# Performance work log

Measured on AMD Instinct MI355X. Metric: run time of the kernel, lower is better.

The kernel has to match this reference:

```python
"""Hybrid diffusion / flow-matching backbone: DEPTH layers over latent tokens with an un-noised context prefix.

Inputs:
  x      (BATCH, SEQ, D_MODEL)      noisy latent tokens (flattened grid, row = t // GRID_W, col = t % GRID_W)
  c      (BATCH, D_MODEL)           per-sample conditioning vector (timestep + pooled condition)
  ctx    (BATCH, CTX_LEN, D_MODEL)  context tokens (no grid, no positions)
  c_ctx  (D_MODEL,)                 learned constant modulation vector for context tokens
  plus per-layer parameters stacked over layers.
Output: latent stream (BATCH, SEQ, D_MODEL).

Even layers: windowed GQA with sink logits + 2-D axial rotary (latent queries also read all context keys)
  in parallel with a short gated depthwise convolution, one combined in-projection, one out-projection.
Odd layers: multi-scale centred pooling mixer in parallel with grouped 2-D Fourier mixing.
Every layer: sandwich RMSNorm + adaLN shift/scale/gate, followed by a gated ConvFFN.
"""
import jax, jax.numpy as jnp
from jax import lax

D_MODEL = 1024
BATCH = 8
SEQ = 2048
DEPTH = 4

GRID_W = 64
CTX_LEN = 256
EPS = 1e-6
N_Q_HEADS = 8
N_KV_HEADS = 2
HEAD_DIM = 64
WINDOW = 128
BLOCK = 128
ROPE_BASE = 10000.0
SCONV_DIM = 512
SCONV_WIDTH = 3
POOL_DIM = 512
N_POOL_GROUPS = 4
POOL_GROUP = POOL_DIM // N_POOL_GROUPS
POOL_WINDOWS = (2, 4, 8, 16)
FFT_DIM = 512
N_FFT_GROUPS = 4
FFT_GROUP = FFT_DIM // N_FFT_GROUPS
D_FF = 2816
FFN_CONV_WIDTH = 3

Q_DIM = N_Q_HEADS * HEAD_DIM
KV_DIM = N_KV_HEADS * HEAD_DIM
ATT_IN = Q_DIM + 2 * KV_DIM + 3 * SCONV_DIM
EVEN_SPLITS = (Q_DIM, Q_DIM + KV_DIM, Q_DIM + 2 * KV_DIM, Q_DIM + 2 * KV_DIM + SCONV_DIM, Q_DIM + 2 * KV_DIM + 2 * SCONV_DIM)
MIX_OUT_EVEN = Q_DIM + SCONV_DIM
MIX_IN_ODD = POOL_DIM + FFT_DIM
N_EVEN = (DEPTH + 1) // 2
N_ODD = DEPTH // 2


def rmsnorm(x, g):
    xf = x.astype(jnp.float32)
    y = xf * lax.rsqrt(jnp.mean(xf * xf, axis=-1, keepdims=True) + EPS)
    return (y * g.astype(jnp.float32)).astype(x.dtype)


def dwconv_centred(u, w):
    k = w.shape[0]
    half = k // 2
    t = u.shape[1]
    up = jnp.pad(u, ((0, 0), (half, k - 1 - half), (0, 0)))
    return sum(up[:, j:j + t] * w[j] for j in range(k))


def _rotate(x, ang):
    f = ang.shape[-1]
    cos = jnp.cos(ang)[:, None, :].astype(x.dtype)
    sin = jnp.sin(ang)[:, None, :].astype(x.dtype)
    x1, x2 = x[..., :f], x[..., f:]
    return jnp.concatenate([x1 * cos - x2 * sin, x2 * cos + x1 * sin], axis=-1)


def rope_2d(x, row, col):
    half = HEAD_DIM // 2
    nf = half // 2
    inv = ROPE_BASE ** (-jnp.arange(nf, dtype=jnp.float32) / nf)
    ang_r = row.astype(jnp.float32)[:, None] * inv
    ang_c = col.astype(jnp.float32)[:, None] * inv
    return jnp.concatenate([_rotate(x[..., :half], ang_r), _rotate(x[..., half:], ang_c)], axis=-1)


def sink_softmax(logits, sink_b):
    m = jnp.maximum(jnp.max(logits, axis=-1, keepdims=True), sink_b)
    e = jnp.exp(logits - m)
    return e / (jnp.sum(e, axis=-1, keepdims=True) + jnp.exp(sink_b - m))


def window_attention(q, k, v, kc, vc, sink):
    b, s = q.shape[:2]
    nb = s // BLOCK
    g = N_Q_HEADS // N_KV_HEADS
    scale = HEAD_DIM ** -0.5
    qb = q.reshape(b, nb, BLOCK, N_KV_HEADS, g, HEAD_DIM)

    def band(t):
        tp = jnp.pad(t, ((0, 0), (BLOCK, BLOCK), (0, 0), (0, 0))).reshape(b, nb + 2, BLOCK, N_KV_HEADS, HEAD_DIM)
        return jnp.concatenate([tp[:, :-2], tp[:, 1:-1], tp[:, 2:]], axis=2)

    kb, vb = band(k), band(v)
    s_win = jnp.einsum('bnqhgd,bnkhd->bnhgqk', qb, kb).astype(jnp.float32) * scale
    qpos = jnp.arange(nb)[:, None] * BLOCK + jnp.arange(BLOCK)[None, :]
    kpos = jnp.arange(nb)[:, None] * BLOCK - BLOCK + jnp.arange(3 * BLOCK)[None, :]
    valid = (jnp.abs(qpos[:, :, None] - kpos[:, None, :]) <= WINDOW) & (kpos[:, None, :] >= 0) & (kpos[:, None, :] < s)
    s_win = jnp.where(valid[None, :, None, None, :, :], s_win, -jnp.inf)
    s_ctx = jnp.einsum('bnqhgd,blhd->bnhgql', qb, kc).astype(jnp.float32) * scale
    sink_b = sink.astype(jnp.float32).reshape(1, 1, N_KV_HEADS, g, 1, 1)
    p = sink_softmax(jnp.concatenate([s_win, s_ctx], axis=-1), sink_b).astype(v.dtype)
    o = (jnp.einsum('bnhgqk,bnkhd->bnqhgd', p[..., :3 * BLOCK], vb)
         + jnp.einsum('bnhgql,blhd->bnqhgd', p[..., 3 * BLOCK:], vc))
    return o.reshape(b, s, Q_DIM)


def context_attention(q, k, v, sink):
    b, l = q.shape[:2]
    g = N_Q_HEADS // N_KV_HEADS
    qg = q.reshape(b, l, N_KV_HEADS, g, HEAD_DIM)
    s = jnp.einsum('blhgd,bmhd->bhglm', qg, k).astype(jnp.float32) * (HEAD_DIM ** -0.5)
    sink_b = sink.astype(jnp.float32).reshape(1, N_KV_HEADS, g, 1, 1)
    p = sink_softmax(s, sink_b).astype(v.dtype)
    o = jnp.einsum('bhglm,bmhd->blhgd', p, v)
    return o.reshape(b, l, Q_DIM)


def even_mixer(hx, hc, w_in, sink, conv_w, w_out, row, col, ctx_out):
    b, s = hx.shape[:2]
    l = hc.shape[1]
    qx, kx, vx, bx, cx, zx = jnp.split(hx @ w_in, EVEN_SPLITS, axis=-1)
    qx = rope_2d(qx.reshape(b, s, N_Q_HEADS, HEAD_DIM), row, col)
    kx = rope_2d(kx.reshape(b, s, N_KV_HEADS, HEAD_DIM), row, col)
    vx = vx.reshape(b, s, N_KV_HEADS, HEAD_DIM)
    if ctx_out:
        qc, kc, vc, bc, cc, zc = jnp.split(hc @ w_in, EVEN_SPLITS, axis=-1)
    else:
        kc, vc = jnp.split(hc @ w_in[:, Q_DIM:Q_DIM + 2 * KV_DIM], 2, axis=-1)
    kc = kc.reshape(b, l, N_KV_HEADS, HEAD_DIM)
    vc = vc.reshape(b, l, N_KV_HEADS, HEAD_DIM)
    ax = window_attention(qx, kx, vx, kc, vc, sink)
    sx = bx * dwconv_centred(cx * zx, conv_w)
    yx = jnp.concatenate([ax, sx], axis=-1) @ w_out
    if not ctx_out:
        return yx, None
    ac = context_attention(qc.reshape(b, l, N_Q_HEADS, HEAD_DIM), kc, vc, sink)
    s_c = bc * dwconv_centred(cc * zc, conv_w)
    yc = jnp.concatenate([ac, s_c], axis=-1) @ w_out
    return yx, yc


def pool_mix(u, w_grp, scale):
    b, t = u.shape[:2]
    uf = u.astype(jnp.float32)
    cs = jnp.pad(jnp.cumsum(uf, axis=1), ((0, 0), (1, 0), (0, 0)))
    pos = jnp.arange(t)
    outs = []
    for gi, w in enumerate(POOL_WINDOWS):
        lo = jnp.clip(pos - w // 2, 0, t)
        hi = jnp.clip(pos + w - w // 2, 0, t)
        sl = slice(gi * POOL_GROUP, (gi + 1) * POOL_GROUP)
        seg = cs[:, :, sl]
        mean = (seg[:, hi] - seg[:, lo]) / (hi - lo).astype(jnp.float32)[:, None]
        outs.append(mean - uf[:, :, sl])
    p = jnp.stack(outs, axis=2).astype(u.dtype)
    y = jnp.einsum('btgc,gcd->btgd', p, w_grp).reshape(b, t, POOL_DIM)
    return y * scale


def fourier_mix(u):
    b, t = u.shape[:2]
    ug = u.astype(jnp.float32).reshape(b, t, N_FFT_GROUPS, FFT_GROUP)
    f = jnp.fft.fftn(ug, axes=(1, 3), norm='ortho').real
    return f.reshape(b, t, FFT_DIM).astype(u.dtype)


def odd_mixer(h, w_in, w_grp, scale, w_out):
    u = h @ w_in
    y = jnp.concatenate([pool_mix(u[..., :POOL_DIM], w_grp, scale), fourier_mix(u[..., POOL_DIM:])], axis=-1)
    return y @ w_out


def conv_ffn(h, w_up, conv_w, w_down):
    gate, val = jnp.split(h @ w_up, 2, axis=-1)
    return (jax.nn.silu(dwconv_centred(gate, conv_w)) * val) @ w_down


def setup_inputs(seed: int = 0) -> dict:
    key = jax.random.key(seed)
    ks = jax.random.split(key, 18)

    def nrm(k, shape, s):
        return jax.random.normal(k, shape, jnp.float32) * s

    return {
        'x': nrm(ks[0], (BATCH, SEQ, D_MODEL), 1.0),
        'c': nrm(ks[1], (BATCH, D_MODEL), 1.0),
        'ctx': nrm(ks[2], (BATCH, CTX_LEN, D_MODEL), 1.0),
        'c_ctx': nrm(ks[3], (D_MODEL,), 1.0),
        'mod_w': nrm(ks[4], (DEPTH, D_MODEL, 6 * D_MODEL), 0.5 * D_MODEL ** -0.5),
        'mod_b': nrm(ks[5], (DEPTH, 6 * D_MODEL), 0.01),
        'norm_g': 1.0 + nrm(ks[6], (DEPTH, 4, D_MODEL), 0.05),
        'att_w_in': nrm(ks[7], (N_EVEN, D_MODEL, ATT_IN), D_MODEL ** -0.5),
        'att_sink': nrm(ks[8], (N_EVEN, N_Q_HEADS), 0.5),
        'sconv_w': nrm(ks[9], (N_EVEN, SCONV_WIDTH, SCONV_DIM), SCONV_WIDTH ** -0.5),
        'att_w_out': nrm(ks[10], (N_EVEN, MIX_OUT_EVEN, D_MODEL), MIX_OUT_EVEN ** -0.5),
        'mix_w_in': nrm(ks[11], (N_ODD, D_MODEL, MIX_IN_ODD), D_MODEL ** -0.5),
        'pool_w_grp': nrm(ks[12], (N_ODD, N_POOL_GROUPS, POOL_GROUP, POOL_GROUP), POOL_GROUP ** -0.5),
        'pool_scale': 1.0 + nrm(ks[13], (N_ODD, POOL_DIM), 0.1),
        'mix_w_out': nrm(ks[14], (N_ODD, MIX_IN_ODD, D_MODEL), MIX_IN_ODD ** -0.5),
        'ffn_w_up': nrm(ks[15], (DEPTH, D_MODEL, 2 * D_FF), D_MODEL ** -0.5),
        'ffn_conv': nrm(ks[16], (DEPTH, FFN_CONV_WIDTH, D_FF), FFN_CONV_WIDTH ** -0.5),
        'ffn_w_down': nrm(ks[17], (DEPTH, D_FF, D_MODEL), D_FF ** -0.5),
    }


def reference(x, c, ctx, c_ctx, mod_w, mod_b, norm_g, att_w_in, att_sink, sconv_w, att_w_out,
              mix_w_in, pool_w_grp, pool_scale, mix_w_out, ffn_w_up, ffn_conv, ffn_w_down):
    s = x.shape[1]
    rows = s // GRID_W
    row = jnp.repeat(jnp.arange(rows), GRID_W)
    col = jnp.tile(jnp.arange(GRID_W), rows)
    silu_c = jax.nn.silu(c)
    silu_cc = jax.nn.silu(c_ctx)
    hctx = ctx
    for i in range(DEPTH):
        even = i % 2 == 0
        ctx_live = any(j % 2 == 0 for j in range(i + 1, DEPTH))
        gains = norm_g[i]
        mod_x = (silu_c @ mod_w[i] + mod_b[i])[:, None, :]
        sh1, sc1, g1, sh2, sc2, g2 = jnp.split(mod_x, 6, axis=-1)
        hx = rmsnorm(x, gains[0]) * (1.0 + sc1) + sh1
        if even or ctx_live:
            mod_c = silu_cc @ mod_w[i] + mod_b[i]
            csh1, csc1, cg1, csh2, csc2, cg2 = jnp.split(mod_c, 6, axis=-1)
            hc = rmsnorm(hctx, gains[0]) * (1.0 + csc1) + csh1
        if even:
            e = i // 2
            yx, yc = even_mixer(hx, hc, att_w_in[e], att_sink[e], sconv_w[e], att_w_out[e], row, col, ctx_live)
        else:
            o = i // 2
            yx = odd_mixer(hx, mix_w_in[o], pool_w_grp[o], pool_scale[o], mix_w_out[o])
            yc = odd_mixer(hc, mix_w_in[o], pool_w_grp[o], pool_scale[o], mix_w_out[o]) if ctx_live else None
        x = x + g1 * rmsnorm(yx, gains[1])
        hx2 = rmsnorm(x, gains[2]) * (1.0 + sc2) + sh2
        x = x + g2 * rmsnorm(conv_ffn(hx2, ffn_w_up[i], ffn_conv[i], ffn_w_down[i]), gains[3])
        if ctx_live:
            hctx = hctx + cg1 * rmsnorm(yc, gains[1])
            hc2 = rmsnorm(hctx, gains[2]) * (1.0 + csc2) + csh2
            hctx = hctx + cg2 * rmsnorm(conv_ffn(hc2, ffn_w_up[i], ffn_conv[i], ffn_w_down[i]), gains[3])
    return x
```

## Files before the change

kernel.hip:

```cpp
#include <hip/hip_runtime.h>
#include <cstdio>
#include <cstdint>

#ifndef MK_PER_PHASE
#define MK_PER_PHASE 0
#endif

#ifndef PROBE_CLASS
#define PROBE_CLASS 0
#endif
#define PROBE_REPS 3
#define GAS __attribute__((address_space(1)))
#define LAS __attribute__((address_space(3)))
typedef unsigned short bf16_t;
typedef short bf16x8 __attribute__((ext_vector_type(8)));
typedef float f32x4 __attribute__((ext_vector_type(4)));
typedef float f32x16 __attribute__((ext_vector_type(16)));
typedef unsigned u32x4 __attribute__((ext_vector_type(4)));
typedef unsigned u32x2 __attribute__((ext_vector_type(2)));
typedef GAS unsigned gu32;
#define RLX_AGENT __ATOMIC_RELAXED, __HIP_MEMORY_SCOPE_AGENT
#define LDS_WAIT() asm volatile("s_waitcnt lgkmcnt(0)" ::: "memory")
#define VM_WAIT() asm volatile("s_waitcnt vmcnt(0)" ::: "memory")

constexpr int DM = 1024, NBATCH = 8, SEQ = 2048, CTXL = 256, DEPTH = 4;
constexpr int MX = NBATCH * SEQ, MC = NBATCH * CTXL, MT = MX + MC;
constexpr int ATT_IN = 2304, DFF = 2816, NUP = 2 * DFF, KMO = 1536;
constexpr float EPS = 1e-6f;
constexpr float QSCALE = 0.125f * 1.4426950408889634f;
constexpr float LOG2E = 1.4426950408889634f;
constexpr int NWAVES = 8, NTHR = 512;

constexpr size_t MiB = 1u << 20;
constexpr size_t WS_CTL = 0, CTL_ZERO_BYTES = 1 * MiB;
constexpr size_t WS_MODX = 1 * MiB, WS_MODC = WS_MODX + (size_t)4 * 8 * 6144 * 4;
constexpr size_t WS_TAB = 2 * MiB;
constexpr size_t WS_WIN = 4 * MiB, SZ_WIN = (size_t)ATT_IN * DM * 2;
constexpr size_t WS_WOUT = 13 * MiB, SZ_WOUT = (size_t)DM * DM * 2;
constexpr size_t WS_WMI = 17 * MiB, SZ_WMI = (size_t)1536 * DM * 2;
constexpr size_t WS_WMO = 23 * MiB, SZ_WMO = (size_t)DM * KMO * 2;
constexpr size_t WS_WUP = 29 * MiB, SZ_WUP = (size_t)NUP * DM * 2;
constexpr size_t WS_WDN = 73 * MiB, SZ_WDN = (size_t)DM * DFF * 2;
constexpr size_t WS_FMAT = 96 * MiB;
constexpr size_t WS_FC = 112 * MiB;
constexpr size_t WS_HCTX = 113 * MiB;
constexpr size_t WS_HX = 122 * MiB;
constexpr size_t WS_Y = 158 * MiB;
constexpr size_t WS_BIG = 194 * MiB;
constexpr size_t WS_UPOOL = WS_BIG, WS_VT = WS_BIG + 20 * MiB, WS_VTC = WS_BIG + 52 * MiB;
constexpr size_t WS_MIX = 293 * MiB;
constexpr size_t WS_SIDE = 348 * MiB;
constexpr size_t WS_END = 368 * MiB;
constexpr int CW_BAR = 4096;
constexpr int SL_OUT = 4, SL_DN = 6;

constexpr int RING_BYTES = 131072, LDSCTL_OFF = RING_BYTES, MISC_OFF = LDSCTL_OFF + 320, LDS_BYTES = 147456;
constexpr int LDS_COSTAB = 122880;

__device__ __forceinline__ unsigned cvt_pk_bf16(float lo, float hi) { unsigned r; asm("v_cvt_pk_bf16_f32 %0, %1, %2" : "=v"(r) : "v"(lo), "v"(hi)); return r; }
__device__ __forceinline__ float bf_lo(unsigned w) { return __uint_as_float(w << 16); }
__device__ __forceinline__ float bf_hi(unsigned w) { return __uint_as_float(w & 0xffff0000u); }
__device__ __forceinline__ float wave_sum(float v) {
#pragma unroll
    for (int o = 1; o < 64; o <<= 1) v += __shfl_xor(v, o);
    return v;
}
__device__ __forceinline__ float silu_f(float x) { return x * __builtin_amdgcn_rcpf(1.0f + __builtin_amdgcn_exp2f(-x * LOG2E)); }

#define XB_TMO      128
#define XB_XCNT(j)  (256  + 64 * (j))
#define XB_XSUB(j)  (1280 + 64 * (j))
#define XB_XGEN(j)  (2304 + 64 * (j))
#define XB_TOP      3328
#define XB_TOPGEN   3392
#define XCD_BAR_WORDS 3456
#define XB_SPIN_CAP (1u << 18)
__device__ __forceinline__ unsigned xb_ld(unsigned* p)              { return __hip_atomic_load(p, __ATOMIC_RELAXED, __HIP_MEMORY_SCOPE_AGENT); }
__device__ __forceinline__ unsigned xb_add(unsigned* p, unsigned v) { return __hip_atomic_fetch_add(p, v, __ATOMIC_RELAXED, __HIP_MEMORY_SCOPE_AGENT); }
__device__ __forceinline__ unsigned xb_xcc_id() { return (unsigned)__builtin_amdgcn_s_getreg((3 << 11) | 20) & 0xFu; }
#define XB_SPIN(cond, bar) do { unsigned _sp = 0; while (cond) { __builtin_amdgcn_s_sleep(1); \
    if ((++_sp & 255u) == 0u) { if (xb_ld(&(bar)[XB_TMO])) break; if (_sp > XB_SPIN_CAP) { atomicAdd(&(bar)[XB_TMO], 1u); break; } } } } while (0)
struct XcdBarrier { unsigned* bar; unsigned x; volatile LAS unsigned* st; };
__device__ __forceinline__ XcdBarrier xcd_barrier_post(unsigned* bar, volatile LAS unsigned* st) {
    XcdBarrier b; b.bar = bar; b.x = xb_xcc_id(); b.st = st;
    if (threadIdx.x == 0) (void)xb_add(&bar[XB_XCNT(b.x)], 1u);
    return b;
}
__device__ __forceinline__ void xcd_barrier_complete(unsigned* bar, unsigned x, unsigned& nloc, unsigned& nx) {
    const unsigned G = gridDim.x * gridDim.y * gridDim.z;
    unsigned sum, cnt, mine, sp = 0u;
    for (;;) {
        sum = 0u; cnt = 0u; mine = 0u;
#pragma unroll
        for (unsigned j = 0; j < 16; ++j) { const unsigned c = xb_ld(&bar[XB_XCNT(j)]); sum += c; cnt += (c > 0u) ? 1u : 0u; mine = (j == x) ? c : mine; }
        if (sum == G) break;
        __builtin_amdgcn_s_sleep(1);
        if ((++sp & 255u) == 0u) { if (xb_ld(&bar[XB_TMO])) break; if (sp > XB_SPIN_CAP) { atomicAdd(&bar[XB_TMO], 1u); break; } }
    }
    nloc = mine > 0u ? mine : 1u; nx = cnt > 0u ? cnt : 1u;
}
__device__ __forceinline__ void xcd_barrier(const XcdBarrier& b) {
    asm volatile("s_waitcnt vmcnt(0)" ::: "memory");
    __syncthreads();
    if (threadIdx.x == 0) {
        unsigned* bar = b.bar; asm volatile("" : "+s"(bar));
        __builtin_amdgcn_s_waitcnt(0);
        unsigned nloc = b.st[0], nx = b.st[1];
        if (nloc == 0u) { xcd_barrier_complete(bar, b.x, nloc, nx); b.st[0] = nloc; b.st[1] = nx; }
        const unsigned old = xb_add(&bar[XB_XSUB(b.x)], 1u);
        const unsigned gen = old / nloc;
        if (old + 1u == (gen + 1u) * nloc) {
            __builtin_amdgcn_fence(__ATOMIC_RELEASE, "agent");
            asm volatile("s_waitcnt vmcnt(0)" ::: "memory");
            const unsigned og = xb_add(&bar[XB_TOP], 1u);
            const unsigned tg = og / nx;
            if (og + 1u == (tg + 1u) * nx) xb_add(&bar[XB_TOPGEN], 1u);
            else XB_SPIN(xb_ld(&bar[XB_TOPGEN]) == tg, bar);
            __builtin_amdgcn_fence(__ATOMIC_ACQUIRE, "agent");
            xb_add(&bar[XB_XGEN(b.x)], 1u);
            asm volatile("s_waitcnt vmcnt(0)" ::: "memory");
        } else {
            XB_SPIN(xb_ld(&bar[XB_XGEN(b.x)]) == gen, bar);
            __builtin_amdgcn_fence(__ATOMIC_ACQUIRE, "agent");
            asm volatile("s_waitcnt vmcnt(0)" ::: "memory");
        }
    }
    __syncthreads();
}

// ... 265 lines not shown
    const float* cv = a.in[1]; const float* cc = a.in[3]; const float* mw = a.in[4] + (size_t)l * DM * 6144; const float* mb = a.in[5] + l * 6144;
    LAS float* sv = (LAS float*)lds; LAS float* red = (LAS float*)(lds + 40960);
    for (int i = tid; i < 9 * DM; i += NTHR) { const int r = i >> 10, k = i & 1023; const float v = r < 8 ? cv[r * DM + k] : cc[k]; sv[i] = v / (1.0f + __expf(-v)); }
    __syncthreads();
    const int col4 = tid % 24, kg = tid / 24;
    if (kg < 21) {
        f32x4 acc[9];
#pragma unroll
        for (int r = 0; r < 9; ++r) acc[r] = (f32x4){0.f, 0.f, 0.f, 0.f};
#pragma unroll 7
        for (int k = kg; k < DM; k += 21) {
            const f32x4 w = *(const f32x4*)(mw + (size_t)k * 6144 + n0 + 4 * col4);
#pragma unroll
            for (int r = 0; r < 9; ++r) acc[r] += w * sv[r * DM + k];
        }
#pragma unroll
        for (int r = 0; r < 9; ++r)
#pragma unroll
            for (int e = 0; e < 4; ++e) red[(kg * 9 + r) * 96 + 4 * col4 + e] = acc[r][e];
    }
    __syncthreads();
    float* modx = (float*)(a.ws + WS_MODX); float* modc = (float*)(a.ws + WS_MODC);
    for (int idx = tid; idx < 9 * 96; idx += NTHR) {
        const int r = idx / 96, n = idx % 96; float s = mb[n0 + n];
        for (int g = 0; g < 21; ++g) s += red[(g * 9 + r) * 96 + n];
        if (r < 8) modx[((size_t)(l * 8 + r)) * 6144 + n0 + n] = s; else modc[(size_t)l * 6144 + n0 + n] = s;
    }
    __syncthreads();
}

__device__ __forceinline__ void fold_in_item(LAS unsigned char* lds, const Args& a, int item, int tid) {
    const int o = item >> 6, g = (item >> 4) & 3, kc = item & 15;
    const float* W = a.in[11] + (size_t)o * DM * DM; bf16_t* WMI = (bf16_t*)(a.ws + WS_WMI + o * SZ_WMI);
    LAS float* Wl = (LAS float*)lds; const LAS float* tab = (const LAS float*)(lds + LDS_COSTAB);
    LAS float* tc = (LAS float*)(lds + 64 * 129 * 4); LAS float* ts = tc + 128;
    if (tid < 128) { tc[tid] = tab[16 * tid]; ts[tid] = tab[(16 * tid - 512) & 2047]; }
    {   f32x4 t[4];
#pragma unroll
        for (int i = 0; i < 4; ++i) { const int idx = tid + NTHR * i, kk = idx >> 5, j4 = idx & 31; t[i] = *(const f32x4*)(W + (size_t)(64 * kc + kk) * DM + 512 + 128 * g + 4 * j4); }
#pragma unroll
        for (int i = 0; i < 4; ++i) { const int idx = tid + NTHR * i, kk = idx >> 5, j4 = idx & 31; LAS float* w = Wl + kk * 129 + 4 * j4; w[0] = t[i][0]; w[1] = t[i][1]; w[2] = t[i][2]; w[3] = t[i][3]; } }
    __syncthreads();
    const int lane = tid & 63, wv = tid >> 6, i32 = lane & 31, hi = lane >> 5, kh = wv >> 2, jb = wv & 3, jp = 32 * jb + i32;
    f32x16 dc, ds;
#pragma unroll
    for (int r = 0; r < 16; ++r) { dc[r] = 0.f; ds[r] = 0.f; }
    const LAS float* arow = Wl + (32 * kh + i32) * 129 + hi;
#pragma unroll 8
    for (int st = 0; st < 64; ++st) {
        const float av = arow[2 * st]; const int ph = ((2 * st + hi) * jp) & 127;
        dc = __builtin_amdgcn_mfma_f32_32x32x2f32(av, tc[ph], dc, 0, 0, 0);
        ds = __builtin_amdgcn_mfma_f32_32x32x2f32(av, ts[ph], ds, 0, 0, 0);
    }
    bf16_t* oc = WMI + (size_t)(512 + 128 * g + jp) * DM + 64 * kc + 32 * kh + 4 * hi; bf16_t* os = oc + (size_t)512 * DM;
#pragma unroll
    for (int q = 0; q < 4; ++q) {
        u32x2 wc, ws_; wc.x = cvt_pk_bf16(dc[4 * q], dc[4 * q + 1]); wc.y = cvt_pk_bf16(dc[4 * q + 2], dc[4 * q + 3]); ws_.x = cvt_pk_bf16(ds[4 * q], ds[4 * q + 1]); ws_.y = cvt_pk_bf16(ds[4 * q + 2], ds[4 * q + 3]);
        *(u32x2*)(oc + 8 * q) = wc; *(u32x2*)(os + 8 * q) = ws_;
    }
    __syncthreads();
}
__device__ __forceinline__ void fold_out_item(LAS unsigned char* lds, const Args& a, int item, int tid) {
    const int o = item >> 6, g = (item >> 4) & 3, nc = item & 15;
    const float* WG = a.in[12] + (size_t)(o * 4 + g) * 128 * 128; const float* SC = a.in[13] + o * 512 + 128 * g; const float* WO = a.in[14] + (size_t)o * DM * DM + (size_t)(128 * g) * DM + 64 * nc;
    bf16_t* WMO = (bf16_t*)(a.ws + WS_WMO + o * SZ_WMO);
    LAS float* Wg = (LAS float*)lds; LAS float* Wo = (LAS float*)(lds + 66560);
    {   f32x4 t[8], u[4];
#pragma unroll
        for (int i = 0; i < 8; ++i) t[i] = *(const f32x4*)(WG + 4 * (tid + NTHR * i));
#pragma unroll
        for (int i = 0; i < 4; ++i) { const int idx = tid + NTHR * i, d = idx >> 4, n4 = idx & 15; u[i] = *(const f32x4*)(WO + (size_t)d * DM + 4 * n4) * SC[d]; }
#pragma unroll
        for (int i = 0; i < 8; ++i) { const int idx = 4 * (tid + NTHR * i), c = idx >> 7, d = idx & 127; LAS float* w = Wg + c * 129 + d; w[0] = t[i][0]; w[1] = t[i][1]; w[2] = t[i][2]; w[3] = t[i][3]; }
#pragma unroll
        for (int i = 0; i < 4; ++i) { const int idx = tid + NTHR * i, d = idx >> 4, n4 = idx & 15; LAS float* w = Wo + d * 65 + 4 * n4; w[0] = u[i][0]; w[1] = u[i][1]; w[2] = u[i][2]; w[3] = u[i][3]; } }
    __syncthreads();
    const int lane = tid & 63, wv = tid >> 6, i32 = lane & 31, hi = lane >> 5, cb = wv & 3, nb = wv >> 2;
    f32x16 dd;
#pragma unroll
    for (int r = 0; r < 16; ++r) dd[r] = 0.f;
    const LAS float* arow = Wg + (32 * cb + i32) * 129 + hi; const LAS float* bcol = Wo + hi * 65 + 32 * nb + i32;
#pragma unroll 8
    for (int st = 0; st < 64; ++st) dd = __builtin_amdgcn_mfma_f32_32x32x2f32(arow[2 * st], bcol[2 * st * 65], dd, 0, 0, 0);
    bf16_t* op = WMO + (size_t)(64 * nc + 32 * nb + i32) * KMO + 128 * g + 32 * cb + 4 * hi;
#pragma unroll
    for (int q = 0; q < 4; ++q) { u32x2 w; w.x = cvt_pk_bf16(dd[4 * q], dd[4 * q + 1]); w.y = cvt_pk_bf16(dd[4 * q + 2], dd[4 * q + 3]); *(u32x2*)(op + 8 * q) = w; }
    __syncthreads();
}

struct TrDesc { const float* src; bf16_t* dst; bf16_t* dst2; int ldn, ldk; };
__device__ __forceinline__ TrDesc tr_decode(const Args& a, int l, int it) {
    constexpr int I_WIN = 16 * 72, I_WOUT = 16 * 32, I_WMI = 16 * 16, I_WMO = 8 * 32, I_WUP = 16 * 176;
    const bool even = (l & 1) == 0; const int eo = l >> 1;
    const int n1 = even ? I_WIN : I_WMI, n2 = even ? I_WOUT : I_WMO;
    TrDesc d; d.dst2 = nullptr; int r = it;
    if (r < n1) {
        if (even) { const int kb = r / 72, nb = r % 72; d.src = a.in[7] + (size_t)eo * DM * ATT_IN + (size_t)(64 * kb) * ATT_IN + 32 * nb; d.ldn = ATT_IN; d.dst = (bf16_t*)(a.ws + WS_WIN + eo * SZ_WIN) + (size_t)(32 * nb) * DM + 64 * kb; d.ldk = DM; }
        else { const int kb = r / 16, nb = r % 16; d.src = a.in[11] + (size_t)eo * DM * DM + (size_t)(64 * kb) * DM + 32 * nb; d.ldn = DM; d.dst = (bf16_t*)(a.ws + WS_WMI + eo * SZ_WMI) + (size_t)(32 * nb) * DM + 64 * kb; d.ldk = DM; }
        return d; }
    r -= n1;
    if (r < n2) {
        const int kb = r / 32, nb = r % 32;
        if (even) { d.src = a.in[10] + (size_t)eo * DM * DM + (size_t)(64 * kb) * DM + 32 * nb; d.ldn = DM; d.dst = (bf16_t*)(a.ws + WS_WOUT + eo * SZ_WOUT) + (size_t)(32 * nb) * DM + 64 * kb; d.ldk = DM; }
        else { d.src = a.in[14] + (size_t)eo * DM * DM + (size_t)(512 + 64 * kb) * DM + 32 * nb; d.ldn = DM; d.dst = (bf16_t*)(a.ws + WS_WMO + eo * SZ_WMO) + (size_t)(32 * nb) * KMO + 512 + 64 * kb; d.dst2 = d.dst + 512; d.ldk = KMO; }
        return d; }
    r -= n2;
    if (r < I_WUP) { const int kb = r / 176, nb = r % 176, j = nb >> 3, sub = nb & 7; const int scol = sub < 4 ? 128 * j + 32 * sub : DFF + 128 * j + 32 * (sub - 4);
        d.src = a.in[15] + (size_t)l * DM * NUP + (size_t)(64 * kb) * NUP + scol; d.ldn = NUP; d.dst = (bf16_t*)(a.ws + WS_WUP + l * SZ_WUP) + (size_t)(32 * nb) * DM + 64 * kb; d.ldk = DM; return d; }
    r -= I_WUP;
    { const int kb = r / 32, nb = r % 32; d.src = a.in[17] + (size_t)l * DFF * DM + (size_t)(64 * kb) * DM + 32 * nb; d.ldn = DM; d.dst = (bf16_t*)(a.ws + WS_WDN + l * SZ_WDN) + (size_t)(32 * nb) * DFF + 64 * kb; d.ldk = DFF; }
    return d;
}
__device__ __forceinline__ void tr_layer(LAS unsigned char* lds, const Args& a, int l, int wr, int nw, int lane, int wave) {
    LAS float* scr = (LAS float*)(lds + wave * 8448);
    const int NIT = ((l & 1) == 0 ? 16 * 72 + 16 * 32 : 16 * 16 + 8 * 32) + 16 * 176 + 44 * 32;
    for (int it = wr; it < NIT; it += 2 * nw) {
        const bool two = it + nw < NIT;
        const TrDesc d0 = tr_decode(a, l, it), d1 = tr_decode(a, l, two ? it + nw : it);
        f32x4 v0[8], v1[8];
        tr_load(d0.src, d0.ldn, lane, v0); tr_load(d1.src, d1.ldn, lane, v1);
        tr_finish(v0, d0.dst, d0.dst2, d0.ldk, scr, lane);
        if (two) tr_finish(v1, d1.dst, d1.dst2, d1.ldk, scr, lane);
    }
}
__device__ __forceinline__ void fold_layer(LAS unsigned char* lds, const Args& a, int o, int rk, int n, int tid) {
    { LAS float* tab = (LAS float*)(lds + LDS_COSTAB); for (int i = tid; i < 2048; i += NTHR) tab[i] = cospif((float)i * (1.0f / 1024.0f)); }
    __syncthreads();
    for (int it = rk; it < 64; it += n) fold_in_item(lds, a, o * 64 + it, tid);
    for (int it = rk; it < 64; it += n) fold_out_item(lds, a, o * 64 + (it + 64) % 64, tid);
    if (o == 0) {
        const LAS float* tab = (const LAS float*)(lds + LDS_COSTAB);
        const int gt = rk * NTHR + tid, NT = n * NTHR;
        bf16_t* FM = (bf16_t*)(a.ws + WS_FMAT);
        for (int idx = gt; idx < 2048 * 256; idx += NT) {
            const int k = idx >> 8, t0 = (idx & 255) * 8, ph0 = (k * t0) & 2047;
            float c = tab[ph0], sn = tab[(ph0 - 512) & 2047]; const float dc = tab[k], dsn = tab[(k - 512) & 2047];
            float vc[8], vs[8];
#pragma unroll
            for (int e = 0; e < 8; ++e) { vc[e] = c * (1.0f / 512.0f); vs[e] = sn * (-1.0f / 512.0f); const float c2 = c * dc - sn * dsn; sn = sn * dc + c * dsn; c = c2; }
            u32x4 w; w.x = cvt_pk_bf16(vc[0], vc[1]); w.y = cvt_pk_bf16(vc[2], vc[3]); w.z = cvt_pk_bf16(vc[4], vc[5]); w.w = cvt_pk_bf16(vc[6], vc[7]);
            *(u32x4*)(FM + (size_t)k * 4096 + t0) = w;
            w.x = cvt_pk_bf16(vs[0], vs[1]); w.y = cvt_pk_bf16(vs[2], vs[3]); w.z = cvt_pk_bf16(vs[4], vs[5]); w.w = cvt_pk_bf16(vs[6], vs[7]);
            *(u32x4*)(FM + (size_t)k * 4096 + 2048 + t0) = w;
        }
        bf16_t* FC = (bf16_t*)(a.ws + WS_FC); const float nc = 0.005524271728019903f;
        for (int idx = gt; idx < 256 * 64; idx += NT) {
            const int k = idx >> 6, ch = idx & 63, s = ch >> 5, t0 = (ch & 31) * 8; float v[8];
#pragma unroll
            for (int e = 0; e < 8; ++e) { const int ph = ((k * (t0 + e)) & 255) * 8; v[e] = s ? -tab[(ph - 512) & 2047] * nc : tab[ph] * nc; }
            u32x4 w; w.x = cvt_pk_bf16(v[0], v[1]); w.y = cvt_pk_bf16(v[2], v[3]); w.z = cvt_pk_bf16(v[4], v[5]); w.w = cvt_pk_bf16(v[6], v[7]);
            *(u32x4*)(FC + (size_t)k * 512 + ch * 8) = w;
        }
    }
    __syncthreads();
}
__device__ __forceinline__ void prologue_a(LAS unsigned char* lds, const Args& a, int tid, int lane, int wave, int G) {
    const int bx = blockIdx.x;
    for (int it = bx; it < 256; it += G) mod_item(lds, a, it, tid);
    tr_layer(lds, a, 0, bx * NWAVES + wave, G * NWAVES, lane, wave);
    { const int gt = bx * NTHR + tid, NT = G * NTHR; float* TC = (float*)(a.ws + WS_TAB); float* TS = TC + 1024;
      for (int idx = gt; idx < 1024; idx += NT) { const int pos = idx >> 4, j = idx & 15; const float inv = powf(10000.0f, -(float)j / 16.0f); const float ang = (float)pos * inv; TC[idx] = cosf(ang); TS[idx] = sinf(ang); } }
    __syncthreads();
}

__device__ __forceinline__ void ld_row_f32(const float* p, int lane, f32x4 (&v)[4]) {
#pragma unroll
    for (int j = 0; j < 4; ++j) v[j] = *(const f32x4*)(p + 4 * lane + 256 * j);
}
__device__ __forceinline__ float row_rs(const f32x4 (&v)[4]) {
    float s = 0.f;
#pragma unroll
    for (int j = 0; j < 4; ++j) s += (v[j][0] * v[j][0] + v[j][1] * v[j][1]) + (v[j][2] * v[j][2] + v[j][3] * v[j][3]);
    return __builtin_amdgcn_rsqf(wave_sum(s) * (1.0f / DM) + EPS);
}
__device__ __forceinline__ void norm_mod_store(const f32x4 (&x)[4], const float* gain, const float* sc, const float* sh, bf16_t* hrow, int lane) {
    const float rs = row_rs(x);
#pragma unroll
    for (int j = 0; j < 4; ++j) {
        const int c = 4 * lane + 256 * j;
        const f32x4 g = *(const f32x4*)(gain + c), s1 = *(const f32x4*)(sc + c), s0 = *(const f32x4*)(sh + c);
        const f32x4 h = (x[j] * rs * g) * (s1 + 1.0f) + s0;
        u32x2 w; w.x = cvt_pk_bf16(h[0], h[1]); w.y = cvt_pk_bf16(h[2], h[3]);
        *(u32x2*)(hrow + c) = w;
    }
}
typedef GAS const float* gcf;
struct RowRegs { f32x4 x[4], y[4], gt[4], sc[4], sh[4]; };
// ... 154 lines not shown
                pa[s2] = __builtin_bit_cast(bf16x8, w0); pa[2 + s2] = __builtin_bit_cast(bf16x8, w1);
            }
            const LAS unsigned char* vb = vbuf + (64 * h + 4 * hi + ((lane & 15) >> 2)) * AT_VP + ((lane >> 4) & 1) * 32 + (lane & 3) * 8;
#pragma unroll
            for (int s = 0; s < 4; ++s) {
#pragma unroll
                for (int d = 0; d < 2; ++d) {
                    const v4i16_t lo = __builtin_amdgcn_ds_read_tr16_b64_v4i16((LAS v4i16_t*)(vb + 16 * s * AT_VP + 64 * d));
                    const v4i16_t hh = __builtin_amdgcn_ds_read_tr16_b64_v4i16((LAS v4i16_t*)(vb + (16 * s + 8) * AT_VP + 64 * d));
                    const bf16x8 vf = (bf16x8){lo[0], lo[1], lo[2], lo[3], hh[0], hh[1], hh[2], hh[3]};
                    if (d == 0) o0 = __builtin_amdgcn_mfma_f32_32x32x16_bf16(pa[s], vf, o0, 0, 0, 0); else o1 = __builtin_amdgcn_mfma_f32_32x32x16_bf16(pa[s], vf, o1, 0, 0, 0);
                }
            }
        }
        if (st + 1 < nst) AT_WRITE((st + 1) & 1);
        __syncthreads();
    }
    {
        const float lt = lsum + __shfl_xor(lsum, 32);
        if (hi == 0) scr[r32] = 1.0f / lt;
        LDS_WAIT();
        LAS unsigned short* stg = (LAS unsigned short*)(lds + AT_STG + wid * AT_STGW);
#pragma unroll
        for (int r = 0; r < 16; ++r) { const int q = crow(r, hi); const float il = scr[q];
            stg[q * 72 + r32] = (unsigned short)(cvt_pk_bf16(o0[r] * il, 0.f) & 0xffffu); stg[q * 72 + 32 + r32] = (unsigned short)(cvt_pk_bf16(o1[r] * il, 0.f) & 0xffffu); }
        LDS_WAIT();
#pragma unroll
        for (int i = 0; i < 4; ++i) { const int row = i * 8 + (lane >> 3), ch = lane & 7; const u32x4 v = *(const LAS u32x4*)((const LAS unsigned char*)stg + row * 144 + ch * 16);
            *(u32x4*)(MIXo + (size_t)(qrow0 + rowoff + row) * KMO + hq * 64 + 8 * ch) = v; }
        LDS_WAIT();
    }
#undef AT_ROW
#undef AT_LOAD
#undef AT_WRITE
}

__device__ __forceinline__ u32x4 ld16(const bf16_t* p) { return *(const u32x4*)p; }
__device__ __forceinline__ void unpack8(const u32x4& w, float (&f)[8]) { f[0] = bf_lo(w.x); f[1] = bf_hi(w.x); f[2] = bf_lo(w.y); f[3] = bf_hi(w.y); f[4] = bf_lo(w.z); f[5] = bf_hi(w.z); f[6] = bf_lo(w.w); f[7] = bf_hi(w.w); }

__device__ __forceinline__ void sconv_pass(const Args& a, int e, int nrows, int gt, int NT) {
    const bf16_t* U = (const bf16_t*)(a.ws + WS_BIG); bf16_t* MIXo = (bf16_t*)(a.ws + WS_MIX); const float* cw = a.in[9] + (size_t)e * 3 * 512;
    for (int idx = gt; idx < nrows * 64; idx += NT) {
        const int row = idx >> 6, ch = idx & 63;
        const int t = row < MX ? (row & (SEQ - 1)) : ((row - MX) & (CTXL - 1)), T = row < MX ? SEQ : CTXL;
        const bf16_t* up = U + (size_t)row * ATT_IN + 8 * ch;
        float bv[8], acc[8];
        unpack8(ld16(up + 768), bv);
#pragma unroll
        for (int q = 0; q < 8; ++q) acc[q] = 0.f;
#pragma unroll
        for (int j = 0; j < 3; ++j) {
            const int tt = t + j - 1;
            if (tt >= 0 && tt < T) {
                float cvv[8], zv[8];
                unpack8(ld16(up + (ptrdiff_t)(j - 1) * ATT_IN + 1280), cvv); unpack8(ld16(up + (ptrdiff_t)(j - 1) * ATT_IN + 1792), zv);
                const f32x4 w0 = *(const f32x4*)(cw + j * 512 + 8 * ch), w1 = *(const f32x4*)(cw + j * 512 + 8 * ch + 4);
#pragma unroll
                for (int q = 0; q < 4; ++q) { acc[q] += w0[q] * (cvv[q] * zv[q]); acc[4 + q] += w1[q] * (cvv[4 + q] * zv[4 + q]); }
            }
        }
        u32x4 w; w.x = cvt_pk_bf16(bv[0] * acc[0], bv[1] * acc[1]); w.y = cvt_pk_bf16(bv[2] * acc[2], bv[3] * acc[3]); w.z = cvt_pk_bf16(bv[4] * acc[4], bv[5] * acc[5]); w.w = cvt_pk_bf16(bv[6] * acc[6], bv[7] * acc[7]);
        *(u32x4*)(MIXo + (size_t)row * KMO + 512 + 8 * ch) = w;
    }
}
__device__ __forceinline__ void pool_pass(const Args& a, int nrows, int gt, int NT) {
    const bf16_t* UP = (const bf16_t*)(a.ws + WS_UPOOL); bf16_t* MIXo = (bf16_t*)(a.ws + WS_MIX);
    for (int idx = gt; idx < nrows * 64; idx += NT) {
        const int row = idx >> 6, ch = idx & 63, g = ch >> 4, hw = 1 << g;
        const int t = row < MX ? (row & (SEQ - 1)) : ((row - MX) & (CTXL - 1)), T = row < MX ? SEQ : CTXL;
        const int lo = t - hw < 0 ? 0 : t - hw, hi = t + hw > T ? T : t + hw;
        const bf16_t* up = UP + (size_t)row * 512 + 8 * ch;
        float acc[8], f[8];
#pragma unroll
        for (int q = 0; q < 8; ++q) acc[q] = 0.f;
        for (int s = lo; s < hi; ++s) { unpack8(ld16(up + (ptrdiff_t)(s - t) * 512), f);
#pragma unroll
            for (int q = 0; q < 8; ++q) acc[q] += f[q]; }
        unpack8(ld16(up), f);
        const float inv = 1.0f / (float)(hi - lo);
#pragma unroll
        for (int q = 0; q < 8; ++q) acc[q] = acc[q] * inv - f[q];
        u32x4 w; w.x = cvt_pk_bf16(acc[0], acc[1]); w.y = cvt_pk_bf16(acc[2], acc[3]); w.z = cvt_pk_bf16(acc[4], acc[5]); w.w = cvt_pk_bf16(acc[6], acc[7]);
        *(u32x4*)(MIXo + (size_t)row * KMO + 8 * ch) = w;
    }
}
__device__ __forceinline__ void ffn_fixup(const Args& a, int layer, int nrows, int gt, int NT) {
    const float* SIDE = (const float*)(a.ws + WS_SIDE); bf16_t* ACT = (bf16_t*)(a.ws + WS_BIG); const float* cw = a.in[16] + (size_t)layer * 3 * DFF;
    const int nblk = nrows >> 6;
    for (int idx = gt; idx < nblk * 2 * (DFF / 4); idx += NT) {
        const int c4 = idx % (DFF / 4), bw = idx / (DFF / 4), blk = bw >> 1, which = bw & 1, col = 4 * c4;
        const int row = blk * 64 + (which ? 63 : 0);
        const int sb = row < MX ? (blk & 31) : ((blk - MX / 64) & 3), nsb = row < MX ? 32 : 4;
        const float* sp = SIDE + ((size_t)(blk * 2 + which) * 3) * DFF + col;
        f32x4 cv = *(const f32x4*)sp; const f32x4 vv = *(const f32x4*)(sp + 2 * DFF);
        if (which == 0 && sb > 0) { const f32x4 gl = *(const f32x4*)(SIDE + ((size_t)((blk - 1) * 2 + 1) * 3 + 1) * DFF + col); cv += *(const f32x4*)(cw + col) * gl; }
        if (which == 1 && sb < nsb - 1) { const f32x4 gf = *(const f32x4*)(SIDE + ((size_t)((blk + 1) * 2 + 0) * 3 + 1) * DFF + col); cv += *(const f32x4*)(cw + 2 * DFF + col) * gf; }
        u32x2 w; w.x = cvt_pk_bf16(silu_f(cv[0]) * vv[0], silu_f(cv[1]) * vv[1]); w.y = cvt_pk_bf16(silu_f(cv[2]) * vv[2], silu_f(cv[3]) * vv[3]);
        *(u32x2*)(ACT + (size_t)row * DFF + col) = w;
    }
}

constexpr int STEPS_PER_LAYER = 13, N_STEPS = 2 + STEPS_PER_LAYER * DEPTH;
enum { ST_NOP = 0, ST_PRO, ST_ROW, ST_GEMM, ST_ATT, ST_POOL, ST_FIX };

__global__ void __launch_bounds__(NTHR, 2) dit_fwd(Args args) {
    extern __shared__ __attribute__((aligned(16))) unsigned char lds_raw[];
    LAS unsigned char* lds = (LAS unsigned char*)lds_raw;
    for (int u = threadIdx.x; u < (LDS_BYTES - LDSCTL_OFF) / 4; u += NTHR) ((LAS unsigned*)(lds + LDSCTL_OFF))[u] = 0u;
    __syncthreads();
    XcdBarrier bar; bar.bar = (unsigned*)(args.ws + WS_CTL) + CW_BAR; bar.x = 0; bar.st = nullptr;
    if (!MK_PER_PHASE) bar = xcd_barrier_post((unsigned*)(args.ws + WS_CTL) + CW_BAR, (volatile LAS unsigned*)(lds + MISC_OFF) + 8);

    for (int st = args.ph_lo; st < args.ph_hi; ++st) {
        int tid = threadIdx.x; asm volatile("" : "+v"(tid));
        int G = gridDim.x, bx = blockIdx.x; asm volatile("" : "+s"(G), "+s"(bx));
        unsigned char* ws = args.ws; asm volatile("" : "+s"(ws));
        const int lane = tid & 63, wave = __builtin_amdgcn_readfirstlane(tid >> 6);
        bf16_t* HX = (bf16_t*)(ws + WS_HX); bf16_t* Yb = (bf16_t*)(ws + WS_Y); bf16_t* MIXb = (bf16_t*)(ws + WS_MIX); bf16_t* BIG = (bf16_t*)(ws + WS_BIG);
        int kind = ST_NOP, l = 0, sub = -1, rw = 0, coff = 0; bool seam = false;
        if (st == 0) { kind = ST_PRO; seam = true; }
        else if (st == 1) { kind = ST_ROW; rw = 0; seam = true; }
        else if (st >= N_STEPS) { seam = true; }
        else { l = (st - 2) / STEPS_PER_LAYER; sub = (st - 2) % STEPS_PER_LAYER; }
        const bool even = (l & 1) == 0; const int eo = l >> 1;
        const bool ctx_live = l < 2;
        const int nrows = ctx_live ? MT : MX, nMt = nrows / 256;
        gm::Call C{}; C.G = G;
        if (sub == 0) {
            kind = ST_GEMM; C.K = DM; C.lda = DM; C.ldb = DM;
            if (even) C.j0 = gm::Job{HX, (const bf16_t*)(ws + WS_WIN + eo * SZ_WIN), BIG, (const float*)(ws + WS_TAB), nullptr, nMt, ATT_IN / 256, gm::K_ROPE, ATT_IN, 0, 0, 0, 0, 1, nullptr};
            else C.j0 = gm::Job{(const bf16_t*)(ws + WS_WMI + eo * SZ_WMI) + (size_t)512 * DM, HX, ws + WS_VT, nullptr, ws + WS_VTC, 4, nMt, gm::K_VT, 0, 0, 0, 0, 0, 1, nullptr};
        } else if (sub == 1) {
            seam = true; C.K = DM; C.lda = DM; C.ldb = DM;
            if (!even) { kind = ST_GEMM; coff = (4 * nMt) % G; C.j0 = gm::Job{HX, (const bf16_t*)(ws + WS_WMI + eo * SZ_WMI), ws + WS_UPOOL, nullptr, nullptr, nMt, 2, gm::K_PLAIN, 512, 0, 0, 0, 0, 1, nullptr}; }
            else if (l == 2) { kind = ST_GEMM; coff = (64 * 9) % G;
                C.j0 = gm::Job{HX + (size_t)MX * DM, (const bf16_t*)(ws + WS_WIN + eo * SZ_WIN) + (size_t)512 * DM, BIG, (const float*)(ws + WS_TAB), nullptr, MC / 256, 1, gm::K_ROPE, ATT_IN, MX, 512, 0, 0, 1, nullptr}; }
        } else if (sub == 2) {
            if (even) { kind = ST_ATT; seam = true; }
            else { kind = ST_GEMM; C.K = SEQ; C.lda = 2 * SEQ; C.ldb = 2 * SEQ;
                C.j0 = gm::Job{(const bf16_t*)(ws + WS_FMAT), (const bf16_t*)(ws + WS_VT), MIXb, nullptr, nullptr, 8, 16, gm::K_DFT, KMO, 0, 512, 8, 0, 1, nullptr}; }
        } else if (sub == 3) {
            if (!even) { kind = ST_GEMM; coff = 128 % G; C.K = SEQ; C.lda = 2 * SEQ; C.ldb = 2 * SEQ;
                C.j0 = gm::Job{(const bf16_t*)(ws + WS_FMAT) + SEQ, (const bf16_t*)(ws + WS_VT) + SEQ, MIXb, nullptr, nullptr, 8, 16, gm::K_DFT, KMO, 0, 1024, 8, 0, 1, nullptr}; }
        } else if (sub == 4) {
            if (!even && ctx_live) { kind = ST_GEMM; C.K = CTXL; C.lda = 2 * CTXL; C.ldb = 2 * CTXL;
                C.j0 = gm::Job{(const bf16_t*)(ws + WS_FC), (const bf16_t*)(ws + WS_VTC), MIXb, nullptr, nullptr, 1, 16, gm::K_DFT, KMO, MX, 512, 1, 0, 1, nullptr}; }
        } else if (sub == 5) {
            if (!even && ctx_live) { kind = ST_GEMM; coff = 16 % G; C.K = CTXL; C.lda = 2 * CTXL; C.ldb = 2 * CTXL;
                C.j0 = gm::Job{(const bf16_t*)(ws + WS_FC) + CTXL, (const bf16_t*)(ws + WS_VTC) + CTXL, MIXb, nullptr, nullptr, 1, 16, gm::K_DFT, KMO, MX, 1024, 1, 0, 1, nullptr}; }
        } else if (sub == 6) {
            if (!even) { kind = ST_POOL; seam = true; }
        } else if (sub == 7) {
            kind = ST_GEMM; seam = true; C.lda = KMO;
            if (even) { C.K = DM; C.ldb = DM; C.j0 = gm::Job{MIXb, (const bf16_t*)(ws + WS_WOUT + eo * SZ_WOUT), Yb, nullptr, nullptr, MX / 256, 4, gm::K_PLAIN, DM, 0, 0, 0, nMt - MX / 256, SL_OUT, (float*)(ws + WS_BIG)}; }
            else { C.K = KMO; C.ldb = KMO; C.j0 = gm::Job{MIXb, (const bf16_t*)(ws + WS_WMO + eo * SZ_WMO), Yb, nullptr, nullptr, MX / 256, 4, gm::K_PLAIN, DM, 0, 0, 0, nMt - MX / 256, SL_OUT, (float*)(ws + WS_BIG)}; }
        } else if (sub == 8) { kind = ST_ROW; rw = 1; seam = true; }
        else if (sub == 9) {
            kind = ST_GEMM; seam = true; C.K = DM; C.lda = DM; C.ldb = DM;
            C.j0 = gm::Job{HX, (const bf16_t*)(ws + WS_WUP + l * SZ_WUP), BIG, args.in[16] + (size_t)l * 3 * DFF, ws + WS_SIDE, nMt, NUP / 256, gm::K_FFN, DFF, 0, 0, 0, 0, 1, nullptr};
        } else if (sub == 10) { kind = ST_FIX; seam = true; }
        else if (sub == 11) {
            kind = ST_GEMM; seam = true; C.K = DFF; C.lda = DFF; C.ldb = DFF;
            C.j0 = gm::Job{BIG, (const bf16_t*)(ws + WS_WDN + l * SZ_WDN), Yb, nullptr, nullptr, MX / 256, 4, gm::K_PLAIN, DM, 0, 0, 0, nMt - MX / 256, SL_DN, (float*)(ws + WS_MIX)};
        } else if (sub == 12) { kind = ST_ROW; rw = 2; seam = true; }
        C.c = bx >= coff ? bx - coff : bx - coff + G;

        if (kind == ST_GEMM) {
            gm::gemm_phase(lds, C, tid);
            const bool hostA = (sub == 0 && even && l + 1 < DEPTH), hostB = (sub == 9 && l + 1 < DEPTH);
            if (hostA || hostB) {
                const int total = C.j0.nM * C.j0.nN, rem = total % G;
                const int rk = rem ? C.c - rem : C.c, n = rem ? G - rem : G;
                if (rk >= 0) { if (hostA) fold_layer(lds, args, l >> 1, rk, n, tid); else tr_layer(lds, args, l + 1, rk * NWAVES + wave, n * NWAVES, lane, wave); __syncthreads(); }
            }
        }
        else if (kind == ST_PRO) prologue_a(lds, args, tid, lane, wave, G);
        else if (kind == ST_ROW) row_phase(args, l, rw, rw == 0 ? MT : nrows, lane, bx * NWAVES + wave, G * NWAVES);
        else if (kind == ST_ATT) {
            const float* sink = args.in[8] + eo * 8;
            for (int u = bx; u < 512 + (l == 0 ? 64 : 0); u += G) {
                if (u < 512) { const int bh = u >> 5, i = u & 31, b = bh >> 1, hk = bh & 1; attn_unit(lds, BIG, MIXb, sink, b, hk, b * SEQ + 64 * i, 64 * i, true, tid); }
                else { const int v = u - 512, bh = v >> 2, i = v & 3, b = bh >> 1, hk = bh & 1; attn_unit(lds, BIG, MIXb, sink, b, hk, MX + b * CTXL + 64 * i, 0, false, tid); }
            }
            sconv_pass(args, eo, nrows, bx * NTHR + tid, G * NTHR);
        }
        else if (kind == ST_POOL) pool_pass(args, nrows, bx * NTHR + tid, G * NTHR);
        else if (kind == ST_FIX) ffn_fixup(args, l, nrows, bx * NTHR + tid, G * NTHR);
        if (!MK_PER_PHASE && seam && st + 1 < args.ph_hi) xcd_barrier(bar);
    }
}

extern "C" void kernel_launch(void* const* d_in, const int* in_sizes, int n_in, void* d_out, int out_size, void* d_ws, size_t ws_size, hipStream_t stream) {
    static int grid = 0;
    if (grid == 0) {
        if (n_in != 18 || out_size != MX * DM || ws_size < WS_END) { fprintf(stderr, "kernel_launch: unexpected shapes (n_in %d, out %d, ws %zu)\n", n_in, out_size, ws_size); grid = -1; return; }
        int dev = 0, cus = 0;
        if (hipGetDevice(&dev) != hipSuccess || hipDeviceGetAttribute(&cus, hipDeviceAttributeMultiprocessorCount, dev) != hipSuccess) { grid = -1; return; }
        if (hipFuncSetAttribute((const void*)dit_fwd, hipFuncAttributeMaxDynamicSharedMemorySize, LDS_BYTES) != hipSuccess) { grid = -1; return; }
        (void)hipGetLastError();
        grid = cus;
    }
    if (grid < 0) return;
    if (hipMemsetAsync((char*)d_ws + WS_CTL, 0, CTL_ZERO_BYTES, stream) != hipSuccess) return;
    Args a{};
    for (int i = 0; i < 18; ++i) a.in[i] = (const float*)d_in[i];
    a.out = (float*)d_out; a.ws = (unsigned char*)d_ws;
#if MK_PER_PHASE
    for (int p = 0; p < N_STEPS; ++p) { a.ph_lo = p; a.ph_hi = p + 1; hipLaunchKernelGGL(dit_fwd, dim3(grid), dim3(NTHR), LDS_BYTES, stream, a); }
#else
    a.ph_lo = 0; a.ph_hi = N_STEPS;
    hipLaunchKernelGGL(dit_fwd, dim3(grid), dim3(NTHR), LDS_BYTES, stream, a);
#if PROBE_CLASS
    for (int r = 0; r < PROBE_REPS; ++r)
        for (int l = 0; l < DEPTH; ++l) {
            const int base = 2 + STEPS_PER_LAYER * l; const bool ev = (l & 1) == 0;
            int lo = -1, hi = -1;
            switch (PROBE_CLASS) {
                case 1: lo = base + 9; hi = lo + 1; break;
                case 2: lo = base + 11; hi = lo + 1; break;
                case 3: lo = base + 0; hi = base + 2; break;
                case 4: lo = base + 7; hi = lo + 1; break;
                case 5: if (ev) { lo = base + 2; hi = lo + 1; } break;
                case 6: if (!ev) { lo = base + 2; hi = base + 7; } break;
                case 7: if (l == 0) { lo = 0; hi = 1; } break;
                case 8: lo = 1; hi = 2; break;
                case 9: lo = base + 10; hi = lo + 1; break;
                case 10: lo = 2 + 3; hi = lo + 1; break;
                case 11: lo = base + 8; hi = lo + 1; a.dry = 1; break;
                case 12: lo = base + 12; hi = lo + 1; a.dry = 1; break;
                case 13: lo = N_STEPS; hi = N_STEPS + 9; break;
            }
            if (lo >= 0) { a.ph_lo = lo; a.ph_hi = hi; hipLaunchKernelGGL(dit_fwd, dim3(grid), dim3(NTHR), LDS_BYTES, stream, a); }
        }
#endif
#endif
}
```

Measured before the change: 2.619 ms.

## Restructure odd-layer DFT to half-spectrum split-K slabs with symmetric combine

The odd-layer Fourier mixing GEMMs now write fp32 split-K partial slabs for only half the frequencies instead of fused K_DFT epilogues. A new combine pass, run inside the pooling phase, sums the slabs and uses conjugate symmetry (P+Q, P−Q) to produce both k and SEQ−k outputs, and computes the Nyquist row separately. The mixer out-projection weight also shrinks to a 1024-wide K by dropping the duplicated block. The context DFT is merged into a single K=512 GEMM. This is meant to halve DFT GEMM work and the out-projection K, at the cost of extra fp32 slab traffic and a combine pass.

```diff
diff --git a/kernel.hip b/kernel.hip
--- a/kernel.hip
+++ b/kernel.hip
@@ -25,7 +25,7 @@
 
 constexpr int DM = 1024, NBATCH = 8, SEQ = 2048, CTXL = 256, DEPTH = 4;
 constexpr int MX = NBATCH * SEQ, MC = NBATCH * CTXL, MT = MX + MC;
-constexpr int ATT_IN = 2304, DFF = 2816, NUP = 2 * DFF, KMO = 1536;
+constexpr int ATT_IN = 2304, DFF = 2816, NUP = 2 * DFF, KMO = 1536  , WMOLD = 1024  ;
 constexpr float EPS = 1e-6f;
 constexpr float QSCALE = 0.125f * 1.4426950408889634f;
 constexpr float LOG2E = 1.4426950408889634f;
@@ -38,13 +38,14 @@
 constexpr size_t WS_WIN = 4 * MiB, SZ_WIN = (size_t)ATT_IN * DM * 2;
 constexpr size_t WS_WOUT = 13 * MiB, SZ_WOUT = (size_t)DM * DM * 2;
 constexpr size_t WS_WMI = 17 * MiB, SZ_WMI = (size_t)1536 * DM * 2;
-constexpr size_t WS_WMO = 23 * MiB, SZ_WMO = (size_t)DM * KMO * 2;
+constexpr size_t WS_WMO = 23 * MiB, SZ_WMO = (size_t)DM * WMOLD * 2;
 constexpr size_t WS_WUP = 29 * MiB, SZ_WUP = (size_t)NUP * DM * 2;
 constexpr size_t WS_WDN = 73 * MiB, SZ_WDN = (size_t)DM * DFF * 2;
 constexpr size_t WS_FMAT = 96 * MiB;
 constexpr size_t WS_FC = 112 * MiB;
 constexpr size_t WS_HCTX = 113 * MiB;
 constexpr size_t WS_HX = 122 * MiB;
+constexpr size_t WS_DSLAB = WS_HX;
 constexpr size_t WS_Y = 158 * MiB;
 constexpr size_t WS_BIG = 194 * MiB;
 constexpr size_t WS_UPOOL = WS_BIG, WS_VT = WS_BIG + 20 * MiB, WS_VTC = WS_BIG + 52 * MiB;
@@ -476,7 +477,7 @@
     const LAS float* arow = Wg + (32 * cb + i32) * 129 + hi; const LAS float* bcol = Wo + hi * 65 + 32 * nb + i32;
 #pragma unroll 8
     for (int st = 0; st < 64; ++st) dd = __builtin_amdgcn_mfma_f32_32x32x2f32(arow[2 * st], bcol[2 * st * 65], dd, 0, 0, 0);
-    bf16_t* op = WMO + (size_t)(64 * nc + 32 * nb + i32) * KMO + 128 * g + 32 * cb + 4 * hi;
+    bf16_t* op = WMO + (size_t)(64 * nc + 32 * nb + i32) * WMOLD + 128 * g + 32 * cb + 4 * hi;
 #pragma unroll
     for (int q = 0; q < 4; ++q) { u32x2 w; w.x = cvt_pk_bf16(dd[4 * q], dd[4 * q + 1]); w.y = cvt_pk_bf16(dd[4 * q + 2], dd[4 * q + 3]); *(u32x2*)(op + 8 * q) = w; }
     __syncthreads();
@@ -496,7 +497,7 @@
     if (r < n2) {
         const int kb = r / 32, nb = r % 32;
         if (even) { d.src = a.in[10] + (size_t)eo * DM * DM + (size_t)(64 * kb) * DM + 32 * nb; d.ldn = DM; d.dst = (bf16_t*)(a.ws + WS_WOUT + eo * SZ_WOUT) + (size_t)(32 * nb) * DM + 64 * kb; d.ldk = DM; }
-        else { d.src = a.in[14] + (size_t)eo * DM * DM + (size_t)(512 + 64 * kb) * DM + 32 * nb; d.ldn = DM; d.dst = (bf16_t*)(a.ws + WS_WMO + eo * SZ_WMO) + (size_t)(32 * nb) * KMO + 512 + 64 * kb; d.dst2 = d.dst + 512; d.ldk = KMO; }
+        else { d.src = a.in[14] + (size_t)eo * DM * DM + (size_t)(512 + 64 * kb) * DM + 32 * nb; d.ldn = DM; d.dst = (bf16_t*)(a.ws + WS_WMO + eo * SZ_WMO) + (size_t)(32 * nb) * WMOLD + 512 + 64 * kb; d.ldk = WMOLD; }
         return d; }
     r -= n2;
     if (r < I_WUP) { const int kb = r / 176, nb = r % 176, j = nb >> 3, sub = nb & 7; const int scol = sub < 4 ? 128 * j + 32 * sub : DFF + 128 * j + 32 * (sub - 4);
@@ -817,6 +818,25 @@
         for (int q = 0; q < 8; ++q) acc[q] = acc[q] * inv - f[q];
         u32x4 w; w.x = cvt_pk_bf16(acc[0], acc[1]); w.y = cvt_pk_bf16(acc[2], acc[3]); w.z = cvt_pk_bf16(acc[4], acc[5]); w.w = cvt_pk_bf16(acc[6], acc[7]);
         *(u32x4*)(MIXo + (size_t)row * KMO + 8 * ch) = w;
+    }
+}
+__device__ __forceinline__ void dft_combine(const Args& a, int gt, int NT, int lane, int gw, int NGW) {
+    const float* SL = (const float*)(a.ws + WS_DSLAB); bf16_t* MIXo = (bf16_t*)(a.ws + WS_MIX); const size_t SS = (size_t)1024 * 4096;
+    for (int idx = gt; idx < 1024 * 512; idx += NT) {
+        const int k = idx >> 9, cc = idx & 511, b = cc >> 6, c8 = (cc & 63) * 8;
+        const float* p = SL + (size_t)k * 4096 + b * 512 + c8;
+        f32x4 P0 = *(const f32x4*)p + *(const f32x4*)(p + SS), P1 = *(const f32x4*)(p + 4) + *(const f32x4*)(p + SS + 4);
+        f32x4 Q0 = *(const f32x4*)(p + 2 * SS) + *(const f32x4*)(p + 3 * SS), Q1 = *(const f32x4*)(p + 2 * SS + 4) + *(const f32x4*)(p + 3 * SS + 4);
+        *(u32x4*)(MIXo + (size_t)(b * SEQ + k) * KMO + 512 + c8) = gm::pack8(P0 + Q0, P1 + Q1);
+        if (k > 0) *(u32x4*)(MIXo + (size_t)(b * SEQ + SEQ - k) * KMO + 512 + c8) = gm::pack8(P0 - Q0, P1 - Q1);
+    }
+    const bf16_t* VT = (const bf16_t*)(a.ws + WS_VT);
+    for (int r = gw; r < NBATCH * 512; r += NGW) {
+        const bf16_t* v = VT + (size_t)r * 2 * SEQ + 8 * lane; float s = 0.f;
+#pragma unroll
+        for (int j = 0; j < 4; ++j) { float f[8]; unpack8(ld16(v + 512 * j), f); s += (f[0] - f[1]) + (f[2] - f[3]) + (f[4] - f[5]) + (f[6] - f[7]); }
+        s = wave_sum(s) * (1.0f / 512.0f);
+        if (lane == 0) MIXo[(size_t)((r >> 9) * SEQ + 1024) * KMO + 512 + (r & 511)] = (bf16_t)(cvt_pk_bf16(s, 0.f) & 0xffffu);
     }
 }
 __device__ __forceinline__ void ffn_fixup(const Args& a, int layer, int nrows, int gt, int NT) {
@@ -873,22 +893,21 @@
         } else if (sub == 2) {
             if (even) { kind = ST_ATT; seam = true; }
             else { kind = ST_GEMM; C.K = SEQ; C.lda = 2 * SEQ; C.ldb = 2 * SEQ;
-                C.j0 = gm::Job{(const bf16_t*)(ws + WS_FMAT), (const bf16_t*)(ws + WS_VT), MIXb, nullptr, nullptr, 8, 16, gm::K_DFT, KMO, 0, 512, 8, 0, 1, nullptr}; }
+                C.j0 = gm::Job{(const bf16_t*)(ws + WS_FMAT), (const bf16_t*)(ws + WS_VT), nullptr, nullptr, nullptr, 0, 16, gm::K_PLAIN, 0, 0, 0, 0, 4, 2, (float*)(ws + WS_DSLAB)}; }
         } else if (sub == 3) {
             if (!even) { kind = ST_GEMM; coff = 128 % G; C.K = SEQ; C.lda = 2 * SEQ; C.ldb = 2 * SEQ;
-                C.j0 = gm::Job{(const bf16_t*)(ws + WS_FMAT) + SEQ, (const bf16_t*)(ws + WS_VT) + SEQ, MIXb, nullptr, nullptr, 8, 16, gm::K_DFT, KMO, 0, 1024, 8, 0, 1, nullptr}; }
+                C.j0 = gm::Job{(const bf16_t*)(ws + WS_FMAT) + SEQ, (const bf16_t*)(ws + WS_VT) + SEQ, nullptr, nullptr, nullptr, 0, 16, gm::K_PLAIN, 0, 0, 0, 0, 4, 2, (float*)(ws + WS_DSLAB) + (size_t)2 * 1024 * 4096}; }
         } else if (sub == 4) {
-            if (!even && ctx_live) { kind = ST_GEMM; C.K = CTXL; C.lda = 2 * CTXL; C.ldb = 2 * CTXL;
+            if (!even && ctx_live) { kind = ST_GEMM; C.K = 2 * CTXL; C.lda = 2 * CTXL; C.ldb = 2 * CTXL;
                 C.j0 = gm::Job{(const bf16_t*)(ws + WS_FC), (const bf16_t*)(ws + WS_VTC), MIXb, nullptr, nullptr, 1, 16, gm::K_DFT, KMO, MX, 512, 1, 0, 1, nullptr}; }
         } else if (sub == 5) {
-            if (!even && ctx_live) { kind = ST_GEMM; coff = 16 % G; C.K = CTXL; C.lda = 2 * CTXL; C.ldb = 2 * CTXL;
-                C.j0 = gm::Job{(const bf16_t*)(ws + WS_FC) + CTXL, (const bf16_t*)(ws + WS_VTC) + CTXL, MIXb, nullptr, nullptr, 1, 16, gm::K_DFT, KMO, MX, 1024, 1, 0, 1, nullptr}; }
+            if (!even) seam = true;
         } else if (sub == 6) {
             if (!even) { kind = ST_POOL; seam = true; }
         } else if (sub == 7) {
             kind = ST_GEMM; seam = true; C.lda = KMO;
             if (even) { C.K = DM; C.ldb = DM; C.j0 = gm::Job{MIXb, (const bf16_t*)(ws + WS_WOUT + eo * SZ_WOUT), Yb, nullptr, nullptr, MX / 256, 4, gm::K_PLAIN, DM, 0, 0, 0, nMt - MX / 256, SL_OUT, (float*)(ws + WS_BIG)}; }
-            else { C.K = KMO; C.ldb = KMO; C.j0 = gm::Job{MIXb, (const bf16_t*)(ws + WS_WMO + eo * SZ_WMO), Yb, nullptr, nullptr, MX / 256, 4, gm::K_PLAIN, DM, 0, 0, 0, nMt - MX / 256, SL_OUT, (float*)(ws + WS_BIG)}; }
+            else { C.K = WMOLD; C.ldb = WMOLD; C.j0 = gm::Job{MIXb, (const bf16_t*)(ws + WS_WMO + eo * SZ_WMO), Yb, nullptr, nullptr, MX / 256, 4, gm::K_PLAIN, DM, 0, 0, 0, nMt - MX / 256, SL_OUT, (float*)(ws + WS_BIG)}; }
         } else if (sub == 8) { kind = ST_ROW; rw = 1; seam = true; }
         else if (sub == 9) {
             kind = ST_GEMM; seam = true; C.K = DM; C.lda = DM; C.ldb = DM;
@@ -919,7 +938,7 @@
             }
             sconv_pass(args, eo, nrows, bx * NTHR + tid, G * NTHR);
         }
-        else if (kind == ST_POOL) pool_pass(args, nrows, bx * NTHR + tid, G * NTHR);
+        else if (kind == ST_POOL) { pool_pass(args, nrows, bx * NTHR + tid, G * NTHR); dft_combine(args, bx * NTHR + tid, G * NTHR, lane, bx * NWAVES + wave, G * NWAVES); }
         else if (kind == ST_FIX) ffn_fixup(args, l, nrows, bx * NTHR + tid, G * NTHR);
         if (!MK_PER_PHASE && seam && st + 1 < args.ph_hi) xcd_barrier(bar);
     }
```

Result: no change. 2.589 ms (-1.1%).
